# Kernel optimization log

Measured on AMD Instinct MI355X. Metric: run time of the kernel, lower is better.

Reference implementation:

```python
import math
import jax, jax.numpy as jnp
from jax import lax

D_MODEL = 1024
BATCH = 16
SEQ = 256
DEPTH = 2
DEC_BATCH = 2
DEC_SEQ = 2048
PAST_LEN = 256

GRID_W = 64
N_MIXERS = 2
N_ATTN_LAYERS = (DEPTH + 1) // 2
N_SSM_LAYERS = DEPTH // 2
N_HEADS = 16
N_KV_HEADS = 4
HEAD_DIM = D_MODEL // N_HEADS
Q_PER_KV = N_HEADS // N_KV_HEADS
QKV_DIM = (N_HEADS + 2 * N_KV_HEADS) * HEAD_DIM
WINDOW = 128
BLOCK = 128
ATTN_SCALE = HEAD_DIM ** -0.5
ROPE_BASE = 10000.0
GROUP_CH = 16
N_GROUPS = D_MODEL // GROUP_CH
STATE_DIM = 64
D_FF = 4 * D_MODEL
N_MOD = 6
RMS_EPS = 1e-6
NEG_INF = -1e30


def _rmsnorm(x, g):
    x32 = x.astype(jnp.float32)
    y = x32 * lax.rsqrt(jnp.mean(x32 * x32, axis=-1, keepdims=True) + RMS_EPS)
    return (y * g.astype(jnp.float32)).astype(x.dtype)


def _modulation(cvec, w_mod, b_mod):
    return jnp.split(jax.nn.silu(cvec) @ w_mod + b_mod, N_MOD, axis=-1)


def _modulate(x, g, shift, scale):
    return _rmsnorm(x, g) * (1 + scale) + shift


def _mlp(h, w1, w2):
    a = jax.nn.relu(h @ w1)
    return (a * a) @ w2


def _split_qkv(qkv):
    b, l = qkv.shape[:2]
    q = qkv[..., :N_HEADS * HEAD_DIM].reshape(b, l, N_HEADS, HEAD_DIM)
    k = qkv[..., N_HEADS * HEAD_DIM:(N_HEADS + N_KV_HEADS) * HEAD_DIM].reshape(b, l, N_KV_HEADS, HEAD_DIM)
    v = qkv[..., (N_HEADS + N_KV_HEADS) * HEAD_DIM:].reshape(b, l, N_KV_HEADS, HEAD_DIM)
    return q, k, v


def _grid_positions(n_tokens):
    rows = n_tokens // GRID_W
    row = jnp.repeat(jnp.arange(rows, dtype=jnp.float32), GRID_W)
    col = jnp.tile(jnp.arange(GRID_W, dtype=jnp.float32), rows)
    return row, col


def _rotate(x, ang):
    cos = jnp.cos(ang)[None, :, None, :].astype(x.dtype)
    sin = jnp.sin(ang)[None, :, None, :].astype(x.dtype)
    x1, x2 = jnp.split(x, 2, axis=-1)
    return jnp.concatenate([x1 * cos - x2 * sin, x1 * sin + x2 * cos], axis=-1)


def _axial_rope(x, row, col):
    n_freq = HEAD_DIM // 4
    freqs = ROPE_BASE ** (-jnp.arange(n_freq, dtype=jnp.float32) / n_freq)
    half = HEAD_DIM // 2
    return jnp.concatenate([_rotate(x[..., :half], row[:, None] * freqs),
                            _rotate(x[..., half:], col[:, None] * freqs)], axis=-1)


def _sink_column(sink, lead_shape):
    s = sink.astype(jnp.float32).reshape((1,) * (len(lead_shape) - 3) + (N_KV_HEADS, Q_PER_KV, 1, 1))
    return jnp.broadcast_to(s, lead_shape + (1,))


def _context_attention(q, k, v, sink):
    b, l = q.shape[:2]
    nb = l // BLOCK
    qb = q.reshape(b, nb, BLOCK, N_KV_HEADS, Q_PER_KV, HEAD_DIM).transpose(1, 0, 2, 3, 4, 5)

    def one_block(q_blk):
        s = jnp.einsum('bqkgd,bckd->bkgqc', q_blk, k).astype(jnp.float32) * ATTN_SCALE
        logits = jnp.concatenate([s, _sink_column(sink, s.shape[:-1])], axis=-1)
        p = jax.nn.softmax(logits, axis=-1)[..., :-1].astype(v.dtype)
        o = jnp.einsum('bkgqc,bckd->bqkgd', p, v)
        return o.reshape(b, BLOCK, N_HEADS * HEAD_DIM)

    out = lax.map(one_block, qb)
    return out.transpose(1, 0, 2, 3).reshape(b, l, N_HEADS * HEAD_DIM)


def _latent_window_attention(q, k, v, k_ctx, v_ctx, sink):
    b, l = q.shape[:2]
    nb = l // BLOCK
    lc = k_ctx.shape[1]
    pad = ((0, 0), (BLOCK, BLOCK), (0, 0), (0, 0))
    kp = jnp.pad(k, pad).reshape(b, nb + 2, BLOCK, N_KV_HEADS, HEAD_DIM)
    vp = jnp.pad(v, pad).reshape(b, nb + 2, BLOCK, N_KV_HEADS, HEAD_DIM)
    kw = jnp.concatenate([kp[:, :-2], kp[:, 1:-1], kp[:, 2:]], axis=2)
    vw = jnp.concatenate([vp[:, :-2], vp[:, 1:-1], vp[:, 2:]], axis=2)
    qb = q.reshape(b, nb, BLOCK, N_KV_HEADS, Q_PER_KV, HEAD_DIM)
    s_win = jnp.einsum('bnqkgd,bnskd->bnkgqs', qb, kw).astype(jnp.float32) * ATTN_SCALE
    s_ctx = jnp.einsum('bnqkgd,bckd->bnkgqc', qb, k_ctx).astype(jnp.float32) * ATTN_SCALE
    r = jnp.arange(BLOCK)[:, None]
    j = jnp.arange(3 * BLOCK)[None, :]
    band = jnp.abs(j - BLOCK - r) <= WINDOW
    kpos = jnp.arange(nb)[:, None] * BLOCK - BLOCK + jnp.arange(3 * BLOCK)[None, :]
    valid = (kpos >= 0) & (kpos < l)
    mask = (band[None, :, :] & valid[:, None, :])[None, :, None, None]
    logits = jnp.concatenate([jnp.where(mask, s_win, NEG_INF), s_ctx,
                              _sink_column(sink, s_ctx.shape[:-1])], axis=-1)
    p = jax.nn.softmax(logits, axis=-1)
    p_win = p[..., :3 * BLOCK].astype(v.dtype)
    p_ctx = p[..., 3 * BLOCK:3 * BLOCK + lc].astype(v.dtype)
    o = (jnp.einsum('bnkgqs,bnskd->bnqkgd', p_win, vw)
         + jnp.einsum('bnkgqc,bckd->bnqkgd', p_ctx, v_ctx))
    return o.reshape(b, l, N_HEADS * HEAD_DIM)


def _complex_affine_combine(left, right):
    ar1, ai1, br1, bi1 = left
    ar2, ai2, br2, bi2 = right
    return (ar1 * ar2 - ai1 * ai2,
            ar1 * ai2 + ai1 * ar2,
            ar2 * br1 - ai2 * bi1 + br2,
            ar2 * bi1 + ai2 * br1 + bi2)


def _ssm_scan(u, lam_re, lam_im, log_dt, b_re, b_im, s0_re, s0_im, reverse):
    lam_re = lam_re.astype(jnp.float32)
    lam_im = lam_im.astype(jnp.float32)
    dt = jnp.exp(log_dt.astype(jnp.float32))[:, None]
    mag = jnp.exp(lam_re * dt)
    ang = lam_im * dt
    ab_re = mag * jnp.cos(ang)
    ab_im = mag * jnp.sin(ang)
    den = lam_re * lam_re + lam_im * lam_im
    num_re = ab_re - 1.0
    num_im = ab_im
    f_re = (num_re * lam_re + num_im * lam_im) / den
    f_im = (num_im * lam_re - num_re * lam_im) / den
    b_re = b_re.astype(jnp.float32)
    b_im = b_im.astype(jnp.float32)
    bb_re = f_re[..., None] * b_re - f_im[..., None] * b_im
    bb_im = f_re[..., None] * b_im + f_im[..., None] * b_re
    bu_re = jnp.einsum('blgc,gpc->blgp', u, bb_re)
    bu_im = jnp.einsum('blgc,gpc->blgp', u, bb_im)
    if reverse:
        bu_re = jnp.flip(bu_re, axis=1)
        bu_im = jnp.flip(bu_im, axis=1)
    s0_re = s0_re.astype(jnp.float32)
    s0_im = s0_im.astype(jnp.float32)
    first_re = ab_re * s0_re - ab_im * s0_im + bu_re[:, 0]
    first_im = ab_re * s0_im + ab_im * s0_re + bu_im[:, 0]
    bu_re = bu_re.at[:, 0].set(first_re)
    bu_im = bu_im.at[:, 0].set(first_im)
    a_re = jnp.broadcast_to(ab_re, bu_re.shape)
    a_im = jnp.broadcast_to(ab_im, bu_im.shape)
    _, _, s_re, s_im = lax.associative_scan(_complex_affine_combine, (a_re, a_im, bu_re, bu_im), axis=1)
    if reverse:
        s_re = jnp.flip(s_re, axis=1)
        s_im = jnp.flip(s_im, axis=1)
    return s_re, s_im


def _bidir_s5(h, s0, lam_re, lam_im, log_dt, b_re, b_im, c_re, c_im, d_skip, w_a, w_b):
    b, l, _ = h.shape
    u = h.astype(jnp.float32).reshape(b, l, N_GROUPS, GROUP_CH)
    y = u * d_skip.astype(jnp.float32).reshape(N_GROUPS, GROUP_CH)
    states = []
    for d in range(2):
        s_re, s_im = _ssm_scan(u, lam_re[d], lam_im[d], log_dt[d], b_re[d], b_im[d],
                               s0[:, d, 0], s0[:, d, 1], reverse=(d == 1))
        y = (y + jnp.einsum('blgp,gcp->blgc', s_re, c_re[d].astype(jnp.float32))
             - jnp.einsum('blgp,gcp->blgc', s_im, c_im[d].astype(jnp.float32)))
        states.append((s_re, s_im))
    y = jax.nn.gelu(y.reshape(b, l, D_MODEL).astype(h.dtype))
    return (y @ w_a) * jax.nn.sigmoid(y @ w_b), states


def setup_inputs(seed: int = 0) -> dict:
    key = jax.random.key(seed)
    ks = jax.random.split(key, 27)

    def nrm(k, shape, scale=1.0):
        return jax.random.normal(k, shape, jnp.float32) * scale

    lam_n = jnp.arange(STATE_DIM, dtype=jnp.float32)
    lam_re = -0.5 + nrm(ks[14], (N_SSM_LAYERS, 2, N_GROUPS, STATE_DIM), 0.01)
    lam_im = math.pi * lam_n + nrm(ks[15], (N_SSM_LAYERS, 2, N_GROUPS, STATE_DIM), 0.01)
    log_dt = jax.random.uniform(ks[16], (N_SSM_LAYERS, 2, N_GROUPS), jnp.float32,
                                math.log(1e-3), math.log(1e-1))
    return {
        "x_prompt": nrm(ks[0], (BATCH, SEQ, D_MODEL)),
        "x_sample": nrm(ks[1], (DEC_BATCH, DEC_SEQ, D_MODEL)),
        "cache_k": nrm(ks[2], (DEC_BATCH, N_ATTN_LAYERS, PAST_LEN, N_KV_HEADS, HEAD_DIM)),
        "cache_v": nrm(ks[3], (DEC_BATCH, N_ATTN_LAYERS, PAST_LEN, N_KV_HEADS, HEAD_DIM)),
        "state_ssm": nrm(ks[4], (DEC_BATCH, N_SSM_LAYERS, 2, 2, N_GROUPS, STATE_DIM), 0.1),
        "c": nrm(ks[5], (DEC_BATCH, D_MODEL)),
        "c_ctx": nrm(ks[6], (D_MODEL,)),
        "norm1_g": 1.0 + nrm(ks[7], (DEPTH, D_MODEL), 0.01),
        "norm2_g": 1.0 + nrm(ks[8], (DEPTH, D_MODEL), 0.01),
        "w_mod": nrm(ks[9], (DEPTH, D_MODEL, N_MOD * D_MODEL), 0.5 * D_MODEL ** -0.5),
        "b_mod": nrm(ks[10], (DEPTH, N_MOD * D_MODEL), 0.01),
        "w_qkv": nrm(ks[11], (N_ATTN_LAYERS, D_MODEL, QKV_DIM), D_MODEL ** -0.5),
        "w_o": nrm(ks[12], (N_ATTN_LAYERS, N_HEADS * HEAD_DIM, D_MODEL), (N_HEADS * HEAD_DIM) ** -0.5),
        "attn_sink": nrm(ks[13], (N_ATTN_LAYERS, N_HEADS), 0.5),
        "ssm_lam_re": lam_re,
        "ssm_lam_im": lam_im,
        "ssm_log_dt": log_dt,
        "ssm_b_re": nrm(ks[17], (N_SSM_LAYERS, 2, N_GROUPS, STATE_DIM, GROUP_CH), (2 * GROUP_CH) ** -0.5),
        "ssm_b_im": nrm(ks[18], (N_SSM_LAYERS, 2, N_GROUPS, STATE_DIM, GROUP_CH), (2 * GROUP_CH) ** -0.5),
        "ssm_c_re": nrm(ks[19], (N_SSM_LAYERS, 2, N_GROUPS, GROUP_CH, STATE_DIM), STATE_DIM ** -0.5),
        "ssm_c_im": nrm(ks[20], (N_SSM_LAYERS, 2, N_GROUPS, GROUP_CH, STATE_DIM), STATE_DIM ** -0.5),
        "ssm_d": nrm(ks[21], (N_SSM_LAYERS, D_MODEL)),
        "glu_w_a": nrm(ks[22], (N_SSM_LAYERS, D_MODEL, D_MODEL), D_MODEL ** -0.5),
        "glu_w_b": nrm(ks[23], (N_SSM_LAYERS, D_MODEL, D_MODEL), D_MODEL ** -0.5),
        "mlp_w1": nrm(ks[24], (DEPTH, D_MODEL, D_FF), D_MODEL ** -0.5),
        "mlp_w2": nrm(ks[25], (DEPTH, D_FF, D_MODEL), D_FF ** -0.5),
        "final_norm_g": 1.0 + nrm(ks[26], (D_MODEL,), 0.01),
    }


def reference(x_prompt, x_sample, cache_k, cache_v, state_ssm, c, c_ctx,
              norm1_g, norm2_g, w_mod, b_mod, w_qkv, w_o, attn_sink,
              ssm_lam_re, ssm_lam_im, ssm_log_dt, ssm_b_re, ssm_b_im, ssm_c_re, ssm_c_im,
              ssm_d, glu_w_a, glu_w_b, mlp_w1, mlp_w2, final_norm_g):
    xp = x_prompt
    xx = x_sample
    bp = xp.shape[0]
    row, col = _grid_positions(xx.shape[1])
    new_k, new_v, new_s = [], [], []
# ... rest of the reference not shown
```

## Files before the change

kernel.hip:

```cpp
#include <hip/hip_runtime.h>
#include <hip/hip_cooperative_groups.h>
#include <cstdio>
#include <cstdint>
namespace cg = cooperative_groups;

#define LAS __attribute__((address_space(3)))
typedef unsigned short bf16_t;
typedef short bf16x8 __attribute__((ext_vector_type(8)));
typedef float f32x4 __attribute__((ext_vector_type(4)));
typedef float f32x16 __attribute__((ext_vector_type(16)));
typedef float f32x2 __attribute__((ext_vector_type(2)));
typedef unsigned u32x4 __attribute__((ext_vector_type(4)));
typedef unsigned u32x2 __attribute__((ext_vector_type(2)));
typedef __bf16 bf16x2v __attribute__((ext_vector_type(2)));
#define DI __device__ __forceinline__

DI unsigned pk2(float a, float b) { f32x2 v = {a, b}; bf16x2v r = __builtin_convertvector(v, bf16x2v); return __builtin_bit_cast(unsigned, r); }
DI float bf2f(unsigned short u) { return __builtin_bit_cast(float, (unsigned)u << 16); }
DI float wave_sum(float v) {
#pragma unroll
    for (int o = 1; o < 64; o <<= 1) v += __shfl_xor(v, o);
    return v;
}

// ... 65 lines not shown
    if (!S.next(0, cur)) return;
    f32x4 acc[2][2][4][2];
#pragma unroll
    for (int a = 0; a < 2; ++a)
#pragma unroll
        for (int b = 0; b < 2; ++b)
#pragma unroll
            for (int m = 0; m < 4; ++m)
#pragma unroll
                for (int n = 0; n < 2; ++n) acc[a][b][m][n] = (f32x4){0.f, 0.f, 0.f, 0.f};
    bf16x8 At[4][2], B0[2][2], B1[2][2];
    const char* cA = PG8_UA(cur); const char* cB = PG8_UB(cur);
    PG8_STAGE(PG8_SB(0, 0), cB, voffB); PG8_STAGE(PG8_SB(0, 1), cB + hstep, voffB); PG8_STAGE(PG8_SA(0, 0), cA, voffA); PG8_STAGE(PG8_SA(0, 1), cA + hstep, voffA);
    if (wr == 1) PG8_BAR;
    PG8_WAIT_V(2); PG8_BAR;
    PG8_STAGE(PG8_SB(1, 0), cB + kstep, voffB); PG8_STAGE(PG8_SA(1, 0), cA + kstep, voffA); PG8_STAGE(PG8_SB(1, 1), cB + hstep + kstep, voffB);
    PG8_WAIT_V(6); PG8_BAR;
    for (;;) {
        const bool has_next = S.next(ui + 1, nxt);
        const char* nA = has_next ? PG8_UA(nxt) : cA; const char* nB = has_next ? PG8_UB(nxt) : cB;
        for (int t = 0; t < nt; t += 2) {
            const bool last = (t == nt - 2);
            const char* a1 = cA + (size_t)(t + 1) * kstep;
            const char* a2 = last ? nA : cA + (size_t)(t + 2) * kstep; const char* b2 = last ? nB : cB + (size_t)(t + 2) * kstep;
            const char* a3 = a2 + kstep; const char* b3 = b2 + kstep;
            PG8_LDB(B0, 0, 0); PG8_LDB(B1, 0, 1); PG8_SCHED; PG8_LDA(At, 0, 0); PG8_STAGE(PG8_SA(1, 1), a1 + hstep, voffA);
            PG8_WAIT_V(8); PG8_WAIT_L(0); PG8_BAR; PG8_MMA(0, 0, At, B0); PG8_MMA(0, 1, At, B1); PG8_BAR; PG8_SCHED;
            PG8_LDA(At, 0, 1); PG8_STAGE(PG8_SB(0, 0), b2, voffB); PG8_STAGE(PG8_SB(0, 1), b2 + hstep, voffB); PG8_STAGE(PG8_SA(0, 0), a2, voffA);
            PG8_WAIT_V(8); PG8_WAIT_L(0); PG8_BAR; PG8_MMA(1, 0, At, B0); PG8_MMA(1, 1, At, B1); PG8_BAR; PG8_SCHED;
            PG8_LDB(B0, 1, 0); PG8_LDB(B1, 1, 1); PG8_SCHED; PG8_LDA(At, 1, 0); PG8_STAGE(PG8_SA(0, 1), a2 + hstep, voffA);
            PG8_WAIT_V(8); PG8_WAIT_L(0); PG8_BAR; PG8_MMA(0, 0, At, B0); PG8_MMA(0, 1, At, B1); PG8_BAR; PG8_SCHED;
            PG8_LDA(At, 1, 1); PG8_STAGE(PG8_SB(1, 0), b3, voffB); PG8_STAGE(PG8_SB(1, 1), b3 + hstep, voffB); PG8_STAGE(PG8_SA(1, 0), a3, voffA);
            PG8_WAIT_V(8); PG8_WAIT_L(0); PG8_BAR; PG8_MMA(1, 0, At, B0); PG8_MMA(1, 1, At, B1); PG8_BAR; PG8_SCHED;
        }
        if (wr == 0) PG8_BAR;
        E(acc, cur, wr, wc, fr, fq);
        if (!has_next) break;
#pragma unroll
        for (int a = 0; a < 2; ++a)
#pragma unroll
            for (int b = 0; b < 2; ++b)
#pragma unroll
                for (int m = 0; m < 4; ++m)
#pragma unroll
                    for (int n = 0; n < 2; ++n) acc[a][b][m][n] = (f32x4){0.f, 0.f, 0.f, 0.f};
        cur = nxt; cA = nA; cB = nB; ++ui;
        if (wr == 1) PG8_BAR;
    }
    PG8_WAIT_V(0);
    PG8_BAR;
#undef PG8_SA
#undef PG8_SB
#undef PG8_STAGE
#undef PG8_LDA
#undef PG8_LDB
#undef PG8_MMA
#undef PG8_WAIT_V
#undef PG8_WAIT_L
#undef PG8_BAR
#undef PG8_SCHED
#undef PG8_UA
#undef PG8_UB
}

struct EpiRelu2 {
    static constexpr bool PERM = true;
    bf16_t* O; int ldc;
    __device__ __forceinline__ void operator()(const f32x4 (&acc)[2][2][4][2], const Unit& u, int wr, int wc, int fr, int fq) const {
        const int row0 = u.pm * BM + wr * 64 + fr, col0 = u.pn * BM + wc * 32 + 8 * fq;
#pragma unroll
        for (int ai = 0; ai < 2; ++ai)
#pragma unroll
            for (int m = 0; m < 4; ++m) { bf16_t* rowp = O + (size_t)(row0 + ai * HALF + m * 16) * ldc + col0;
#pragma unroll
                for (int bj = 0; bj < 2; ++bj) { f32x4 v0 = acc[ai][bj][m][0], v1 = acc[ai][bj][m][1];
#pragma unroll
                    for (int j = 0; j < 4; ++j) { const float a = fmaxf(v0[j], 0.f), b = fmaxf(v1[j], 0.f); v0[j] = a * a; v1[j] = b * b; }
                    u32x4 w; w.x = pk2(v0[0], v0[1]); w.y = pk2(v0[2], v0[3]); w.z = pk2(v1[0], v1[1]); w.w = pk2(v1[2], v1[3]);
                    *(u32x4*)(rowp + bj * HALF) = w; } }
    }
};
struct EpiResid {
    static constexpr bool PERM = true;
    const float* res0; const float* res1; float* X; float* P1; const float* gate;
    __device__ __forceinline__ void operator()(const f32x4 (&acc)[2][2][4][2], const Unit& u, int wr, int wc, int fr, int fq) const {
        const int vec = u.pm < 16 ? 0 : (u.pm < 24 ? 1 : 2);
        const float* gv_ = gate + vec * 6144; const float* rs = u.pm < 16 ? res0 : res1;
        const int col0 = u.pn * BM + wc * 32 + 8 * fq;
        f32x4 gv[2][2];
#pragma unroll
        for (int bj = 0; bj < 2; ++bj)
#pragma unroll
            for (int n = 0; n < 2; ++n) gv[bj][n] = *(const f32x4*)(gv_ + col0 + bj * HALF + n * 4);
#pragma unroll
        for (int ai = 0; ai < 2; ++ai)
#pragma unroll
            for (int m = 0; m < 4; ++m) { const size_t off = (size_t)(u.pm * BM + ai * HALF + wr * 64 + m * 16 + fr) * D + col0;
#pragma unroll
                for (int bj = 0; bj < 2; ++bj)
#pragma unroll
                    for (int n = 0; n < 2; ++n) { f32x4 o = gv[bj][n] * acc[ai][bj][m][n]; const size_t e = off + bj * HALF + n * 4;
                        if (u.ks == 0) { o += *(const f32x4*)(rs + e); *(f32x4*)(X + e) = o; } else { *(f32x4*)(P1 + e) = o; } } }
    }
};
struct EpiGlu {
    static constexpr bool PERM = true;
    float* X; const float* gate;
    __device__ __forceinline__ void operator()(const f32x4 (&acc)[2][2][4][2], const Unit& u, int wr, int wc, int fr, int fq) const {
        const int vec = u.pm < 16 ? 0 : (u.pm < 24 ? 1 : 2);
        const float* gv_ = gate + vec * 6144;
        const int col0 = u.pn * HALF + wc * 32 + 8 * fq;
        f32x4 gv[2];
#pragma unroll
        for (int n = 0; n < 2; ++n) gv[n] = *(const f32x4*)(gv_ + col0 + n * 4);
#pragma unroll
        for (int ai = 0; ai < 2; ++ai)
#pragma unroll
            for (int m = 0; m < 4; ++m) { const size_t off = (size_t)(u.pm * BM + ai * HALF + wr * 64 + m * 16 + fr) * D + col0;
#pragma unroll
                for (int n = 0; n < 2; ++n) { const f32x4 a = acc[ai][0][m][n], b = acc[ai][1][m][n]; f32x4 o;
#pragma unroll
                    for (int j = 0; j < 4; ++j) o[j] = a[j] / (1.f + __expf(-b[j]));
                    const size_t e = off + n * 4; *(f32x4*)(X + e) = *(const f32x4*)(X + e) + gv[n] * o; } }
    }
};
struct EpiQkv {
    static constexpr bool PERM = false;
    bf16_t* QB; bf16_t* KB; bf16_t* VT; float* outK; float* outV; const float* ropec; const float* ropes;
    __device__ __forceinline__ void operator()(const f32x4 (&acc)[2][2][4][2], const Unit& u, int wr, int wc, int fr, int fq) const {
        const bool lat = u.pm >= 16;
#pragma unroll
        for (int ai = 0; ai < 2; ++ai)
#pragma unroll
            for (int m = 0; m < 4; ++m) {
                const int row = u.pm * BM + ai * HALF + wr * 64 + m * 16 + fr;
                f32x4 cs = {1.f, 1.f, 1.f, 1.f}, sn = {0.f, 0.f, 0.f, 0.f};
                if (lat && u.pn < 5) { const int tp = row & 2047; cs = *(const f32x4*)(ropec + tp * 32 + (wc & 1) * 16 + 4 * fq); sn = *(const f32x4*)(ropes + tp * 32 + (wc & 1) * 16 + 4 * fq); }
#pragma unroll
                for (int bj = 0; bj < 2; ++bj) {
                    f32x4 x1 = acc[ai][bj][m][0], x2 = acc[ai][bj][m][1];
                    const int cl = bj * HALF + wc * 32 + 4 * fq;
                    if (u.pn < 5) {
                        f32x4 y1 = x1 * cs - x2 * sn, y2 = x1 * sn + x2 * cs;
                        if (u.pn < 4) { y1 = y1 * (0.125f * 1.44269504089f); y2 = y2 * (0.125f * 1.44269504089f); }
                        bf16_t* dst = (u.pn < 4) ? (QB + (size_t)row * D + u.pn * BM + cl) : (KB + (size_t)row * 256 + cl);
                        u32x2 w1, w2; w1.x = pk2(y1[0], y1[1]); w1.y = pk2(y1[2], y1[3]); w2.x = pk2(y2[0], y2[1]); w2.y = pk2(y2[2], y2[3]);
                        *(u32x2*)dst = w1; *(u32x2*)(dst + 16) = w2;
                        if (u.pn == 4 && !lat) { *(f32x4*)(outK + (size_t)row * 256 + cl) = x1; *(f32x4*)(outK + (size_t)row * 256 + cl + 16) = x2; }
                    } else {
#pragma unroll
                        for (int j = 0; j < 4; ++j) { VT[(size_t)(cl + j) * KROWS + row] = (bf16_t)(pk2(x1[j], 0.f) & 0xffffu); VT[(size_t)(cl + 16 + j) * KROWS + row] = (bf16_t)(pk2(x2[j], 0.f) & 0xffffu); }
                        if (!lat) { *(f32x4*)(outV + (size_t)row * 256 + cl) = x1; *(f32x4*)(outV + (size_t)row * 256 + cl + 16) = x2; }
                    }
                }
            }
    }
};
}

DI void transpose_item(const float* W, int K, int N, bf16_t* WT, int k0, int n0, int drow0, LAS float* scr, int lane) {
#pragma unroll 8
    for (int i = 0; i < 32; ++i) { const int kk = 2 * i + (lane >> 5); scr[kk * 33 + (lane & 31)] = W[(size_t)(k0 + kk) * N + n0 + (lane & 31)]; }
    asm volatile("" ::: "memory");
    const int c = lane & 7;
#pragma unroll
    for (int j = 0; j < 4; ++j) { const int n = (lane >> 3) + 8 * j; const LAS float* s = scr + (8 * c) * 33 + n;
        u32x4 o; o.x = pk2(s[0 * 33], s[1 * 33]); o.y = pk2(s[2 * 33], s[3 * 33]); o.z = pk2(s[4 * 33], s[5 * 33]); o.w = pk2(s[6 * 33], s[7 * 33]);
        *(u32x4*)(WT + (size_t)(drow0 + n) * K + k0 + 8 * c) = o; }
    asm volatile("" ::: "memory");
}
DI void transpose_mat(const float* W, int K, int N, bf16_t* WT, int item, LAS float* scr, int lane, int glu  ) {
    const int nblk = N / 32, kb = item / nblk, nb = item % nblk, n0 = 32 * nb;
    int drow0 = n0;
    if (glu) drow0 = 256 * (n0 >> 7) + (n0 & 127) + (glu == 2 ? 128 : 0);
    transpose_item(W, K, N, WT, 64 * kb, n0, drow0, scr, lane);
}

DI void prep_phase(const Params& P, LAS unsigned char* lds) {
    const int tid = threadIdx.x, wid = tid >> 6, lane = tid & 63, G = gridDim.x, bid = blockIdx.x;
    unsigned char* ws = P.ws;
    if (bid < 192) {
        LAS float* sl = (LAS float*)lds;
        LAS float* red = (LAS float*)(lds + 12288);
        for (int e = tid; e < 3072; e += 512) { const int v = e >> 10, k = e & 1023; const float x = (v == 0) ? P.in[6][k] : P.in[5][(v - 1) * 1024 + k]; sl[e] = x / (1.f + __expf(-x)); }
        __syncthreads();
        const int l = bid / 96, n0 = (bid % 96) * 64, cq = lane & 15, kr = lane >> 4;
        const float* wm = P.in[9] + (size_t)l * 1024 * 6144 + n0 + 4 * cq;
        f32x4 a0 = {0.f, 0.f, 0.f, 0.f}, a1 = a0, a2 = a0;
#pragma unroll 8
        for (int i = 0; i < 32; ++i) { const int k = 128 * wid + 4 * i + kr; const f32x4 w = *(const f32x4*)(wm + (size_t)k * 6144);
            a0 += w * sl[k]; a1 += w * sl[1024 + k]; a2 += w * sl[2048 + k]; }
#pragma unroll
        for (int j = 0; j < 4; ++j) { a0[j] += __shfl_xor(a0[j], 16); a0[j] += __shfl_xor(a0[j], 32); a1[j] += __shfl_xor(a1[j], 16); a1[j] += __shfl_xor(a1[j], 32); a2[j] += __shfl_xor(a2[j], 16); a2[j] += __shfl_xor(a2[j], 32); }
        if (kr == 0) { *(LAS f32x4*)(red + (wid * 3 + 0) * 64 + 4 * cq) = a0; *(LAS f32x4*)(red + (wid * 3 + 1) * 64 + 4 * cq) = a1; *(LAS f32x4*)(red + (wid * 3 + 2) * 64 + 4 * cq) = a2; }
        __syncthreads();
        if (tid < 192) { const int v = tid >> 6, cc = tid & 63; float s = P.in[10][l * 6144 + n0 + cc];
#pragma unroll
            for (int w = 0; w < 8; ++w) s += red[(w * 3 + v) * 64 + cc];
            ((float*)(ws + WS_MOD))[(l * 3 + v) * 6144 + n0 + cc] = s; }
    }
    {
        LAS float* scr = (LAS float*)(lds + 32768 + wid * 8704);
        const int gw = bid * 8 + wid, NGW = G * 8;
        constexpr int I_QKV = 16 * 48, I_O = 16 * 32, I_G = 16 * 32, I_1 = 16 * 128, I_2 = 64 * 32;
        constexpr int NIT = I_QKV + I_O + 2 * I_G + 2 * I_1 + 2 * I_2;
        for (int it = gw; it < NIT; it += NGW) {
            int r = it;
            if (r < I_QKV) { transpose_mat(P.in[11], 1024, 1536, (bf16_t*)(ws + WS_WQKV), r, scr, lane, 0); continue; } r -= I_QKV;
            if (r < I_O) { transpose_mat(P.in[12], 1024, 1024, (bf16_t*)(ws + WS_WO), r, scr, lane, 0); continue; } r -= I_O;
            if (r < I_G) { transpose_mat(P.in[22], 1024, 1024, (bf16_t*)(ws + WS_WGLU), r, scr, lane, 1); continue; } r -= I_G;
            if (r < I_G) { transpose_mat(P.in[23], 1024, 1024, (bf16_t*)(ws + WS_WGLU), r, scr, lane, 2); continue; } r -= I_G;
            if (r < 2 * I_1) { const int l = r / I_1; transpose_mat(P.in[24] + (size_t)l * D * FF, 1024, 4096, (bf16_t*)(ws + WS_W1) + (size_t)l * D * FF, r % I_1, scr, lane, 0); continue; } r -= 2 * I_1;
            { const int l = r / I_2; transpose_mat(P.in[25] + (size_t)l * D * FF, 4096, 1024, (bf16_t*)(ws + WS_W2) + (size_t)l * D * FF, r % I_2, scr, lane, 0); }
        }
    }
    const int gt = bid * 512 + tid, NGT = G * 512;
    for (int e = gt; e < 2 * 256 * 256; e += NGT) {
        const int tok = e >> 8, c = e & 255;
        ((bf16_t*)(ws + WS_KB))[(size_t)(T + tok) * 256 + c] = (bf16_t)(pk2(P.in[2][e], 0.f) & 0xffffu);
    }
    for (int e = gt; e < 2 * 256 * 256; e += NGT) {
        const int c = e >> 9, tok = e & 511;
        ((bf16_t*)(ws + WS_VT))[(size_t)c * KROWS + T + tok] = (bf16_t)(pk2(P.in[3][tok * 256 + c], 0.f) & 0xffffu);
    }
    for (int e = gt; e < 2048 * 32; e += NGT) {
        const int tp = e >> 5, k = e & 31, f = k & 15; const float pos = (k >> 4) ? (float)(tp & 63) : (float)(tp >> 6);
        const float freq = powf(10000.f, -(float)f / 16.f); const float ang = pos * freq;
        ((float*)(ws + WS_ROPE))[e] = cosf(ang); ((float*)(ws + WS_ROPE))[2048 * 32 + e] = sinf(ang);
    }
    for (int e = gt; e < 2 * 64 * 64; e += NGT) {
        const int dg = e >> 6, p = e & 63;
        const float dt = expf(P.in[16][dg]), lre = P.in[14][e], lim = P.in[15][e];
        const float mag = expf(lre * dt), ang = lim * dt; const float are = mag * cosf(ang), aim = mag * sinf(ang);
        const float den = lre * lre + lim * lim, nre = are - 1.f, nim = aim;
        const float fre = (nre * lre + nim * lim) / den, fim = (nim * lre - nre * lim) / den;
        ((float*)(ws + WS_ABAR))[e * 2] = are; ((float*)(ws + WS_ABAR))[e * 2 + 1] = aim;
        bf16_t* bbm = (bf16_t*)(ws + WS_BBM) + (size_t)dg * 128 * 16; bf16_t* ccm = (bf16_t*)(ws + WS_CCM) + (size_t)dg * 16 * 128;
        for (int c = 0; c < 16; ++c) {
            const float br = P.in[17][(size_t)e * 16 + c], bi = P.in[18][(size_t)e * 16 + c];
            bbm[p * 16 + c] = (bf16_t)(pk2(fre * br - fim * bi, 0.f) & 0xffffu);
            bbm[(64 + p) * 16 + c] = (bf16_t)(pk2(fre * bi + fim * br, 0.f) & 0xffffu);
            const float cr = P.in[19][((size_t)dg * 16 + c) * 64 + p], ci = P.in[20][((size_t)dg * 16 + c) * 64 + p];
            const int k = 4 * (p & 31) + 2 * (p >> 5);
            ccm[c * 128 + k] = (bf16_t)(pk2(cr, 0.f) & 0xffffu); ccm[c * 128 + k + 1] = (bf16_t)(pk2(-ci, 0.f) & 0xffffu);
        }
    }
}

template <int MODE>
DI void norm_phase(const Params& P, const float* gain, const float* modl, int sh_off, int sc_off) {
    const int tid = threadIdx.x, wid = tid >> 6, lane = tid & 63;
    float* X = (float*)(P.ws + WS_X); const float* P1 = (const float*)(P.ws + WS_P1); bf16_t* HB = (bf16_t*)(P.ws + WS_HB);
    for (int row = blockIdx.x * 8 + wid; row < T; row += gridDim.x * 8) {
        const float* src = (MODE == 0) ? (row < TCTX ? P.in[0] + (size_t)row * D : P.in[1] + (size_t)(row - TCTX) * D) : X + (size_t)row * D;
        f32x4 v[4]; float ss = 0.f;
#pragma unroll
        for (int j = 0; j < 4; ++j) { v[j] = *(const f32x4*)(src + 4 * lane + 256 * j);
            if (MODE >= 2) { v[j] += *(const f32x4*)(P1 + (size_t)row * D + 4 * lane + 256 * j); if (MODE == 2) *(f32x4*)(X + (size_t)row * D + 4 * lane + 256 * j) = v[j]; }
            ss += (v[j][0] * v[j][0] + v[j][1] * v[j][1]) + (v[j][2] * v[j][2] + v[j][3] * v[j][3]); }
        const float rinv = rsqrtf(wave_sum(ss) * (1.f / D) + 1e-6f);
        if (MODE == 3) {
#pragma unroll
            for (int j = 0; j < 4; ++j) { const f32x4 g = *(const f32x4*)(gain + 4 * lane + 256 * j); *(f32x4*)(P.out + (size_t)row * D + 4 * lane + 256 * j) = v[j] * rinv * g; }
        } else {
            const int vec = row < TCTX ? 0 : (row < TCTX + LLAT ? 1 : 2); const float* mv = modl + vec * 6144;
#pragma unroll
            for (int j = 0; j < 4; ++j) { const int c = 4 * lane + 256 * j; const f32x4 g = *(const f32x4*)(gain + c), sc = *(const f32x4*)(mv + sc_off + c), sh = *(const f32x4*)(mv + sh_off + c);
                const f32x4 h = (v[j] * rinv * g) * (sc + 1.f) + sh; u32x2 w; w.x = pk2(h[0], h[1]); w.y = pk2(h[2], h[3]); *(u32x2*)(HB + (size_t)row * D + c) = w; }
        }
    }
}

DI void attn_phase(const Params& P, LAS unsigned char* lds) {
    const int tid = threadIdx.x, wid = tid >> 6, lane = tid & 63, r = lane & 15, g4 = lane >> 4;
    const bf16_t* QB = (const bf16_t*)(P.ws + WS_QB); const bf16_t* KB = (const bf16_t*)(P.ws + WS_KB); const bf16_t* VT = (const bf16_t*)(P.ws + WS_VT); bf16_t* OB = (bf16_t*)(P.ws + WS_OB);
    const float LOG2E = 1.44269504089f;
    const int lrow = tid >> 3, lch = tid & 7;
    for (int u = blockIdx.x; u < 1024; u += gridDim.x) {
        int h, tok0, win0, nwin, ctx0, ipos0; bool lat;
        if (u < 512) { const int b = u >> 5; h = (u >> 1) & 15; const int n = u & 1; tok0 = 256 * b + 128 * n; win0 = 0; nwin = 0; ctx0 = 256 * b; lat = false; ipos0 = 0; }
        else { const int v = u - 512, b = v >> 8; h = (v >> 4) & 15; const int n = v & 15; const int tb = TCTX + LLAT * b; tok0 = tb + 128 * n;
            const int j0 = (128 * n - 128) < 0 ? 0 : (128 * n - 128), j1 = (128 * n + 256) > LLAT ? LLAT : (128 * n + 256);
            win0 = tb + j0; nwin = (j1 - j0) >> 6; ctx0 = T + 256 * b; lat = true; ipos0 = 128 * n - j0; }
        const int kvh = h >> 2, ntile = nwin + 4;
        const bf16_t* qp = QB + (size_t)(tok0 + 16 * wid + r) * D + h * 64 + 8 * g4;
        const bf16x8 qb0 = *(const bf16x8*)qp, qb1 = *(const bf16x8*)(qp + 32);
        float m_run = P.in[13][h] * LOG2E, l_run = (g4 == 0) ? 1.f : 0.f;
        f32x4 o[4];
#pragma unroll
        for (int dt = 0; dt < 4; ++dt) o[dt] = (f32x4){0.f, 0.f, 0.f, 0.f};
        const int iq = ipos0 + 16 * wid + r;
        u32x4 kreg, vreg;
        { const int tk = (0 < nwin) ? win0 : ctx0;
          kreg = *(const u32x4*)(KB + (size_t)(tk + lrow) * 256 + kvh * 64 + lch * 8); vreg = *(const u32x4*)(VT + (size_t)(kvh * 64 + lrow) * KROWS + tk + lch * 8); }
        *(LAS u32x4*)(lds + lrow * 144 + lch * 16) = kreg; *(LAS u32x4*)(lds + 9216 + lrow * 144 + lch * 16) = vreg;
        __syncthreads();
        for (int t = 0; t < ntile; ++t) {
            LAS unsigned char* Kb = lds + (t & 1) * 18432; LAS unsigned char* Vb = Kb + 9216;
            if (t + 1 < ntile) { const int tk = (t + 1 < nwin) ? win0 + 64 * (t + 1) : ctx0 + 64 * (t + 1 - nwin);
                kreg = *(const u32x4*)(KB + (size_t)(tk + lrow) * 256 + kvh * 64 + lch * 8); vreg = *(const u32x4*)(VT + (size_t)(kvh * 64 + lrow) * KROWS + tk + lch * 8); }
            int cls = 0;
            if (lat && t < nwin) { const int iq0 = ipos0 + 16 * wid, dmin = 64 * t - (iq0 + 15), dmax = 64 * t + 63 - iq0; cls = (dmax < -128 || dmin > 128) ? 2 : ((dmin >= -128 && dmax <= 128) ? 0 : 1); }
            if (cls != 2) {
            f32x4 s[4];
#pragma unroll
            for (int kt = 0; kt < 4; ++kt) {
                const bf16x8 a0 = *(const LAS bf16x8*)(Kb + (16 * kt + r) * 144 + g4 * 16), a1 = *(const LAS bf16x8*)(Kb + (16 * kt + r) * 144 + 64 + g4 * 16);
                f32x4 z = {0.f, 0.f, 0.f, 0.f};
                z = __builtin_amdgcn_mfma_f32_16x16x32_bf16(a0, qb0, z, 0, 0, 0);
                s[kt] = __builtin_amdgcn_mfma_f32_16x16x32_bf16(a1, qb1, z, 0, 0, 0);
            }
            float mx = -3.0e38f;
            if (cls == 1) {
#pragma unroll
                for (int kt = 0; kt < 4; ++kt)
#pragma unroll
                    for (int i = 0; i < 4; ++i) { const int dj = 64 * t + 16 * kt + 4 * g4 + i - iq; if (dj > 128 || dj < -128) s[kt][i] = -1.0e30f; }
            }
#pragma unroll
            for (int kt = 0; kt < 4; ++kt)
#pragma unroll
                for (int i = 0; i < 4; ++i) mx = fmaxf(mx, s[kt][i]);
            mx = fmaxf(mx, __shfl_xor(mx, 16)); mx = fmaxf(mx, __shfl_xor(mx, 32));
            const float mnew = fmaxf(m_run, mx), alpha = __builtin_amdgcn_exp2f(m_run - mnew); m_run = mnew;
            float ls = 0.f;
#pragma unroll
            for (int kt = 0; kt < 4; ++kt)
#pragma unroll
                for (int i = 0; i < 4; ++i) { const float p = __builtin_amdgcn_exp2f(s[kt][i] - mnew); s[kt][i] = p; ls += p; }
            l_run = l_run * alpha + ls;
#pragma unroll
            for (int dt = 0; dt < 4; ++dt) o[dt] *= alpha;
            u32x4 pw01, pw23;
            pw01.x = pk2(s[0][0], s[0][1]); pw01.y = pk2(s[0][2], s[0][3]); pw01.z = pk2(s[1][0], s[1][1]); pw01.w = pk2(s[1][2], s[1][3]);
            pw23.x = pk2(s[2][0], s[2][1]); pw23.y = pk2(s[2][2], s[2][3]); pw23.z = pk2(s[3][0], s[3][1]); pw23.w = pk2(s[3][2], s[3][3]);
            const bf16x8 pb01 = __builtin_bit_cast(bf16x8, pw01), pb23 = __builtin_bit_cast(bf16x8, pw23);
#pragma unroll
            for (int dt = 0; dt < 4; ++dt) {
                const LAS unsigned char* vr = Vb + (16 * dt + r) * 144 + g4 * 8;
                u32x4 va; const u32x2 l0 = *(const LAS u32x2*)(vr), h0 = *(const LAS u32x2*)(vr + 32), l1 = *(const LAS u32x2*)(vr + 64), h1 = *(const LAS u32x2*)(vr + 96);
                va.x = l0.x; va.y = l0.y; va.z = h0.x; va.w = h0.y;
// ... 190 lines not shown
#define XB_TOPGEN   3392
#define XCD_BAR_WORDS 3456
#define XB_SPIN_CAP (1u << 18)
DI unsigned xb_ld(unsigned* p)              { return __hip_atomic_load(p, __ATOMIC_RELAXED, __HIP_MEMORY_SCOPE_AGENT); }
DI unsigned xb_add(unsigned* p, unsigned v) { return __hip_atomic_fetch_add(p, v, __ATOMIC_RELAXED, __HIP_MEMORY_SCOPE_AGENT); }
DI unsigned xb_xcc_id() { return (unsigned)__builtin_amdgcn_s_getreg((3 << 11) | 20) & 0xFu; }
#define XB_SPIN(cond, bar) do { unsigned _sp = 0; while (cond) { __builtin_amdgcn_s_sleep(1); \
    if ((++_sp & 255u) == 0u) { if (xb_ld(&(bar)[XB_TMO])) break; if (_sp > XB_SPIN_CAP) { atomicAdd(&(bar)[XB_TMO], 1u); break; } } } } while (0)
struct XcdBarrier { unsigned* bar; unsigned x; volatile LAS unsigned* st; };
DI XcdBarrier xcd_barrier_post(unsigned* bar, volatile LAS unsigned* st) {
    XcdBarrier b; b.bar = bar; b.x = xb_xcc_id(); b.st = st;
    if (threadIdx.x == 0) (void)xb_add(&bar[XB_XCNT(b.x)], 1u);
    return b;
}
DI void xcd_barrier_complete(unsigned* bar, unsigned x, unsigned& nloc, unsigned& nx) {
    const unsigned G = gridDim.x * gridDim.y * gridDim.z;
    unsigned sum, cnt, mine, sp = 0u;
    for (;;) {
        sum = 0u; cnt = 0u; mine = 0u;
#pragma unroll
        for (unsigned j = 0; j < 16; ++j) { const unsigned c = xb_ld(&bar[XB_XCNT(j)]); sum += c; cnt += (c > 0u) ? 1u : 0u; mine = (j == x) ? c : mine; }
        if (sum == G) break;
        __builtin_amdgcn_s_sleep(1);
        if ((++sp & 255u) == 0u) { if (xb_ld(&bar[XB_TMO])) break; if (sp > XB_SPIN_CAP) { atomicAdd(&bar[XB_TMO], 1u); break; } }
    }
    nloc = mine > 0u ? mine : 1u; nx = cnt > 0u ? cnt : 1u;
}
DI void xcd_barrier(const XcdBarrier& b) {
    asm volatile("s_waitcnt vmcnt(0)" ::: "memory");
    __syncthreads();
    if (threadIdx.x == 0) {
        unsigned* bar = b.bar;
        __builtin_amdgcn_s_waitcnt(0);
        unsigned nloc = b.st[0], nx = b.st[1];
        if (nloc == 0u) { xcd_barrier_complete(bar, b.x, nloc, nx); b.st[0] = nloc; b.st[1] = nx; }
        const unsigned old = xb_add(&bar[XB_XSUB(b.x)], 1u);
        const unsigned gen = old / nloc;
        if (old + 1u == (gen + 1u) * nloc) {
            __builtin_amdgcn_fence(__ATOMIC_RELEASE, "agent");
            asm volatile("s_waitcnt vmcnt(0)" ::: "memory");
            const unsigned og = xb_add(&bar[XB_TOP], 1u);
            const unsigned tg = og / nx;
            if (og + 1u == (tg + 1u) * nx) xb_add(&bar[XB_TOPGEN], 1u);
            else XB_SPIN(xb_ld(&bar[XB_TOPGEN]) == tg, bar);
            __builtin_amdgcn_fence(__ATOMIC_ACQUIRE, "agent");
            xb_add(&bar[XB_XGEN(b.x)], 1u);
            asm volatile("s_waitcnt vmcnt(0)" ::: "memory");
        } else {
            XB_SPIN(xb_ld(&bar[XB_XGEN(b.x)]) == gen, bar);
            __builtin_amdgcn_fence(__ATOMIC_ACQUIRE, "agent");
            asm volatile("s_waitcnt vmcnt(0)" ::: "memory");
        }
    }
    __syncthreads();
}

constexpr int NPHASE = 16;
#ifndef REPMASK
#define REPMASK 0
#endif
#ifndef EXTRA_SYNCS
#define EXTRA_SYNCS 0
#endif
constexpr int LDS_BYTES = 147456;
__global__ void __launch_bounds__(512, 2) fwd_kernel(Params P) {
    extern __shared__ __attribute__((aligned(16))) unsigned char lds_raw[];
    LAS unsigned char* lds = (LAS unsigned char*)lds_raw;
    cg::grid_group grid = cg::this_grid();
    unsigned char* ws = P.ws;
    const float* MOD = (const float*)(ws + WS_MOD);
    const int lo = P.ph_lo, hi = P.ph_hi, G = gridDim.x;
    volatile LAS unsigned* MISC = (volatile LAS unsigned*)(lds + 131072);
    if (threadIdx.x < 64) MISC[threadIdx.x] = 0u;
    __syncthreads();
    XcdBarrier bar = xcd_barrier_post((unsigned*)ws, MISC + 8);
    if (hi < 0) grid.sync();
#define IN(k) (lo <= (k) && (k) < hi)
#define SYNC(k) do { if (IN(k) && IN((k) + 1)) { xcd_barrier(bar); } } while (0)
#define PHASE(k, ...) do { if (IN(k)) { __VA_ARGS__; if ((REPMASK >> (k)) & 1) { xcd_barrier(bar); __VA_ARGS__; } } SYNC(k); } while (0)
#define GEMM_QKV { pg8::Gemm g{(const bf16_t*)(ws + WS_HB), (const bf16_t*)(ws + WS_WQKV), D, D}; pg8::StaticOrder S; S.init(T, NQKV, 1, G, blockIdx.x); \
        pg8::EpiQkv E{(bf16_t*)(ws + WS_QB), (bf16_t*)(ws + WS_KB), (bf16_t*)(ws + WS_VT), P.out + OUT_K, P.out + OUT_V, (const float*)(ws + WS_ROPE), (const float*)(ws + WS_ROPE) + 2048 * 32}; \
        pg8::gemm_phase(lds, g, S, E); }
#define GEMM_WO { pg8::Gemm g{(const bf16_t*)(ws + WS_OB), (const bf16_t*)(ws + WS_WO), D, D / 2}; pg8::StaticOrder S; S.init(T, D, 2, G, blockIdx.x); \
        pg8::EpiResid E{P.in[0], P.in[1] - (size_t)TCTX * D, (float*)(ws + WS_X), (float*)(ws + WS_P1), MOD + 2048}; \
        pg8::gemm_phase(lds, g, S, E); }
#define GEMM_MLP1(l) { pg8::Gemm g{(const bf16_t*)(ws + WS_HB), (const bf16_t*)(ws + WS_W1) + (size_t)(l) * D * FF, D, D}; pg8::StaticOrder S; S.init(T, FF, 1, G, blockIdx.x); \
        pg8::EpiRelu2 E{(bf16_t*)(ws + WS_AB), FF}; pg8::gemm_phase(lds, g, S, E); }
#define GEMM_MLP2(l) { pg8::Gemm g{(const bf16_t*)(ws + WS_AB), (const bf16_t*)(ws + WS_W2) + (size_t)(l) * D * FF, FF, FF / 2}; pg8::StaticOrder S; S.init(T, D, 2, G, blockIdx.x); \
        pg8::EpiResid E{(const float*)(ws + WS_X), (const float*)(ws + WS_X), (float*)(ws + WS_X), (float*)(ws + WS_P1), MOD + (l) * 3 * 6144 + 5120}; \
        pg8::gemm_phase(lds, g, S, E); }
#define GEMM_GLU { pg8::Gemm g{(const bf16_t*)(ws + WS_QB), (const bf16_t*)(ws + WS_WGLU), D, D}; pg8::StaticOrder S; S.init(T, 2 * D, 1, G, blockIdx.x); \
        pg8::EpiGlu E{(float*)(ws + WS_X), MOD + 3 * 6144 + 2048}; pg8::gemm_phase(lds, g, S, E); }
    PHASE(0, prep_phase(P, lds));
    for (int x = 0; x < EXTRA_SYNCS; ++x) xcd_barrier(bar);
    PHASE(1, norm_phase<0>(P, P.in[7], MOD, 0, 1024));
    PHASE(2, GEMM_QKV);
    PHASE(3, attn_phase(P, lds));
    PHASE(4, GEMM_WO);
    PHASE(5, norm_phase<2>(P, P.in[8], MOD, 3072, 4096));
    PHASE(6, GEMM_MLP1(0));
    PHASE(7, GEMM_MLP2(0));
    PHASE(8, norm_phase<2>(P, P.in[7] + D, MOD + 3 * 6144, 0, 1024));
    PHASE(9, ssm_pass1(P));
    PHASE(10, ssm_pass3(P, lds));
    PHASE(11, GEMM_GLU);
    PHASE(12, norm_phase<1>(P, P.in[8] + D, MOD + 3 * 6144, 3072, 4096));
    PHASE(13, GEMM_MLP1(1));
    PHASE(14, GEMM_MLP2(1));
    PHASE(15, norm_phase<3>(P, P.in[26], MOD, 0, 0));
#undef IN
}

#ifndef MK_MULTI
#define MK_MULTI 0
#endif
extern "C" void kernel_launch(void* const* d_in, const int* in_sizes, int n_in, void* d_out, int out_size, void* d_ws, size_t ws_size, hipStream_t stream) {
    static int grid = 0;
    if (grid == 0) {
        int dev = 0, cus = 0, per_cu = 0;
        hipGetDevice(&dev);
        hipDeviceGetAttribute(&cus, hipDeviceAttributeMultiprocessorCount, dev);
        hipFuncSetAttribute((const void*)fwd_kernel, hipFuncAttributeMaxDynamicSharedMemorySize, LDS_BYTES);
        hipOccupancyMaxActiveBlocksPerMultiprocessor(&per_cu, (const void*)fwd_kernel, 512, LDS_BYTES);
        if (per_cu < 1) { fprintf(stderr, "occupancy query gave %d\n", per_cu); per_cu = 1; }
        if (per_cu > 1) per_cu = 1;
        grid = cus * per_cu;
        if (grid > 256) grid = 256;
    }
    (void)hipMemsetAsync(d_ws, 0, 16384, stream);
    Params p{};
    for (int i = 0; i < 27; ++i) p.in[i] = (const float*)d_in[i];
    p.out = (float*)d_out; p.ws = (unsigned char*)d_ws;
#if MK_MULTI
    for (int k = 0; k < NPHASE; ++k) { p.ph_lo = k; p.ph_hi = k + 1; hipLaunchKernelGGL(fwd_kernel, dim3(grid), dim3(512), LDS_BYTES, stream, p); }
#else
    p.ph_lo = 0; p.ph_hi = NPHASE;
    void* args[] = {&p};
    hipError_t e = hipLaunchCooperativeKernel((const void*)fwd_kernel, dim3(grid), dim3(512), args, LDS_BYTES, stream);
    if (e != hipSuccess) fprintf(stderr, "cooperative launch failed: %s (grid %d)\n", hipGetErrorString(e), grid);
#endif
}
```

Before: 694.0 us.

## Store split-K partials in bf16 and defer their reduction into later epilogues

The second split-K partial of the residual GEMMs is now stored as bf16 in two ping-pong buffers instead of fp32. It is folded in later, either in the next residual or GLU epilogue or in the norm phase, instead of being written back into X in the norm phase. This halves partial-sum traffic and removes the X write-back in norm mode 2, at the cost of bf16 rounding on half the K-reduction. The prep-phase modulation GEMV is also batched to issue 16 loads at once, and the SSM B/C discretisation loop is spread across 16x more threads.

```diff
diff --git a/kernel.hip b/kernel.hip
--- a/kernel.hip
+++ b/kernel.hip
@@ -171,7 +171,7 @@
 };
 struct EpiResid {
     static constexpr bool PERM = true;
-    const float* res0; const float* res1; float* X; float* P1; const float* gate;
+    const float* res0; const float* res1; float* X; bf16_t* P1; const float* gate; const bf16_t* Pin;
     __device__ __forceinline__ void operator()(const f32x4 (&acc)[2][2][4][2], const Unit& u, int wr, int wc, int fr, int fq) const {
         const int vec = u.pm < 16 ? 0 : (u.pm < 24 ? 1 : 2);
         const float* gv_ = gate + vec * 6144; const float* rs = u.pm < 16 ? res0 : res1;
@@ -186,15 +186,20 @@
 #pragma unroll
             for (int m = 0; m < 4; ++m) { const size_t off = (size_t)(u.pm * BM + ai * HALF + wr * 64 + m * 16 + fr) * D + col0;
 #pragma unroll
-                for (int bj = 0; bj < 2; ++bj)
-#pragma unroll
-                    for (int n = 0; n < 2; ++n) { f32x4 o = gv[bj][n] * acc[ai][bj][m][n]; const size_t e = off + bj * HALF + n * 4;
-                        if (u.ks == 0) { o += *(const f32x4*)(rs + e); *(f32x4*)(X + e) = o; } else { *(f32x4*)(P1 + e) = o; } } }
+                for (int bj = 0; bj < 2; ++bj) {
+                    const size_t e = off + bj * HALF;
+                    f32x4 o0 = gv[bj][0] * acc[ai][bj][m][0], o1 = gv[bj][1] * acc[ai][bj][m][1];
+                    if (u.ks == 0) { o0 += *(const f32x4*)(rs + e); o1 += *(const f32x4*)(rs + e + 4);
+                        if (Pin) { const u32x4 pw = *(const u32x4*)(Pin + e);
+                            o0[0] += __builtin_bit_cast(float, pw.x << 16); o0[1] += __builtin_bit_cast(float, pw.x & 0xffff0000u); o0[2] += __builtin_bit_cast(float, pw.y << 16); o0[3] += __builtin_bit_cast(float, pw.y & 0xffff0000u);
+                            o1[0] += __builtin_bit_cast(float, pw.z << 16); o1[1] += __builtin_bit_cast(float, pw.z & 0xffff0000u); o1[2] += __builtin_bit_cast(float, pw.w << 16); o1[3] += __builtin_bit_cast(float, pw.w & 0xffff0000u); }
+                        *(f32x4*)(X + e) = o0; *(f32x4*)(X + e + 4) = o1; }
+                    else { u32x4 w; w.x = pk2(o0[0], o0[1]); w.y = pk2(o0[2], o0[3]); w.z = pk2(o1[0], o1[1]); w.w = pk2(o1[2], o1[3]); *(u32x4*)(P1 + e) = w; } } }
     }
 };
 struct EpiGlu {
     static constexpr bool PERM = true;
-    float* X; const float* gate;
+    float* X; const float* gate; const bf16_t* Pin;
     __device__ __forceinline__ void operator()(const f32x4 (&acc)[2][2][4][2], const Unit& u, int wr, int wc, int fr, int fq) const {
         const int vec = u.pm < 16 ? 0 : (u.pm < 24 ? 1 : 2);
         const float* gv_ = gate + vec * 6144;
@@ -210,7 +215,9 @@
                 for (int n = 0; n < 2; ++n) { const f32x4 a = acc[ai][0][m][n], b = acc[ai][1][m][n]; f32x4 o;
 #pragma unroll
                     for (int j = 0; j < 4; ++j) o[j] = a[j] / (1.f + __expf(-b[j]));
-                    const size_t e = off + n * 4; *(f32x4*)(X + e) = *(const f32x4*)(X + e) + gv[n] * o; } }
+                    const size_t e = off + n * 4; f32x4 xo = *(const f32x4*)(X + e) + gv[n] * o;
+                    { const u32x2 pw = *(const u32x2*)(Pin + e); xo[0] += __builtin_bit_cast(float, pw.x << 16); xo[1] += __builtin_bit_cast(float, pw.x & 0xffff0000u); xo[2] += __builtin_bit_cast(float, pw.y << 16); xo[3] += __builtin_bit_cast(float, pw.y & 0xffff0000u); }
+                    *(f32x4*)(X + e) = xo; } }
     }
 };
 struct EpiQkv {
@@ -276,9 +283,12 @@
         const int l = bid / 96, n0 = (bid % 96) * 64, cq = lane & 15, kr = lane >> 4;
         const float* wm = P.in[9] + (size_t)l * 1024 * 6144 + n0 + 4 * cq;
         f32x4 a0 = {0.f, 0.f, 0.f, 0.f}, a1 = a0, a2 = a0;
-#pragma unroll 8
-        for (int i = 0; i < 32; ++i) { const int k = 128 * wid + 4 * i + kr; const f32x4 w = *(const f32x4*)(wm + (size_t)k * 6144);
-            a0 += w * sl[k]; a1 += w * sl[1024 + k]; a2 += w * sl[2048 + k]; }
+#pragma unroll
+        for (int hb = 0; hb < 2; ++hb) { f32x4 wv[16];
+#pragma unroll
+            for (int i = 0; i < 16; ++i) wv[i] = *(const f32x4*)(wm + (size_t)(128 * wid + 4 * (16 * hb + i) + kr) * 6144);
+#pragma unroll
+            for (int i = 0; i < 16; ++i) { const int k = 128 * wid + 4 * (16 * hb + i) + kr; a0 += wv[i] * sl[k]; a1 += wv[i] * sl[1024 + k]; a2 += wv[i] * sl[2048 + k]; } }
 #pragma unroll
         for (int j = 0; j < 4; ++j) { a0[j] += __shfl_xor(a0[j], 16); a0[j] += __shfl_xor(a0[j], 32); a1[j] += __shfl_xor(a1[j], 16); a1[j] += __shfl_xor(a1[j], 32); a2[j] += __shfl_xor(a2[j], 16); a2[j] += __shfl_xor(a2[j], 32); }
         if (kr == 0) { *(LAS f32x4*)(red + (wid * 3 + 0) * 64 + 4 * cq) = a0; *(LAS f32x4*)(red + (wid * 3 + 1) * 64 + 4 * cq) = a1; *(LAS f32x4*)(red + (wid * 3 + 2) * 64 + 4 * cq) = a2; }
@@ -317,35 +327,35 @@
         const float freq = powf(10000.f, -(float)f / 16.f); const float ang = pos * freq;
         ((float*)(ws + WS_ROPE))[e] = cosf(ang); ((float*)(ws + WS_ROPE))[2048 * 32 + e] = sinf(ang);
     }
-    for (int e = gt; e < 2 * 64 * 64; e += NGT) {
-        const int dg = e >> 6, p = e & 63;
+    for (int idx = gt; idx < 2 * 64 * 64 * 16; idx += NGT) {
+        const int e = idx >> 4, c = idx & 15, dg = e >> 6, p = e & 63;
         const float dt = expf(P.in[16][dg]), lre = P.in[14][e], lim = P.in[15][e];
         const float mag = expf(lre * dt), ang = lim * dt; const float are = mag * cosf(ang), aim = mag * sinf(ang);
         const float den = lre * lre + lim * lim, nre = are - 1.f, nim = aim;
         const float fre = (nre * lre + nim * lim) / den, fim = (nim * lre - nre * lim) / den;
-        ((float*)(ws + WS_ABAR))[e * 2] = are; ((float*)(ws + WS_ABAR))[e * 2 + 1] = aim;
+        if (c == 0) { ((float*)(ws + WS_ABAR))[e * 2] = are; ((float*)(ws + WS_ABAR))[e * 2 + 1] = aim; }
         bf16_t* bbm = (bf16_t*)(ws + WS_BBM) + (size_t)dg * 128 * 16; bf16_t* ccm = (bf16_t*)(ws + WS_CCM) + (size_t)dg * 16 * 128;
-        for (int c = 0; c < 16; ++c) {
-            const float br = P.in[17][(size_t)e * 16 + c], bi = P.in[18][(size_t)e * 16 + c];
-            bbm[p * 16 + c] = (bf16_t)(pk2(fre * br - fim * bi, 0.f) & 0xffffu);
-            bbm[(64 + p) * 16 + c] = (bf16_t)(pk2(fre * bi + fim * br, 0.f) & 0xffffu);
-            const float cr = P.in[19][((size_t)dg * 16 + c) * 64 + p], ci = P.in[20][((size_t)dg * 16 + c) * 64 + p];
-            const int k = 4 * (p & 31) + 2 * (p >> 5);
-            ccm[c * 128 + k] = (bf16_t)(pk2(cr, 0.f) & 0xffffu); ccm[c * 128 + k + 1] = (bf16_t)(pk2(-ci, 0.f) & 0xffffu);
-        }
+        const float br = P.in[17][idx], bi = P.in[18][idx];
+        bbm[p * 16 + c] = (bf16_t)(pk2(fre * br - fim * bi, 0.f) & 0xffffu);
+        bbm[(64 + p) * 16 + c] = (bf16_t)(pk2(fre * bi + fim * br, 0.f) & 0xffffu);
+        const float cr = P.in[19][((size_t)dg * 16 + c) * 64 + p], ci = P.in[20][((size_t)dg * 16 + c) * 64 + p];
+        const int k = 4 * (p & 31) + 2 * (p >> 5);
+        ccm[c * 128 + k] = (bf16_t)(pk2(cr, 0.f) & 0xffffu); ccm[c * 128 + k + 1] = (bf16_t)(pk2(-ci, 0.f) & 0xffffu);
     }
 }
 
 template <int MODE>
-DI void norm_phase(const Params& P, const float* gain, const float* modl, int sh_off, int sc_off) {
+DI void norm_phase(const Params& P, const float* gain, const float* modl, int sh_off, int sc_off, const bf16_t* P1) {
     const int tid = threadIdx.x, wid = tid >> 6, lane = tid & 63;
-    float* X = (float*)(P.ws + WS_X); const float* P1 = (const float*)(P.ws + WS_P1); bf16_t* HB = (bf16_t*)(P.ws + WS_HB);
+    float* X = (float*)(P.ws + WS_X); bf16_t* HB = (bf16_t*)(P.ws + WS_HB);
     for (int row = blockIdx.x * 8 + wid; row < T; row += gridDim.x * 8) {
         const float* src = (MODE == 0) ? (row < TCTX ? P.in[0] + (size_t)row * D : P.in[1] + (size_t)(row - TCTX) * D) : X + (size_t)row * D;
         f32x4 v[4]; float ss = 0.f;
 #pragma unroll
         for (int j = 0; j < 4; ++j) { v[j] = *(const f32x4*)(src + 4 * lane + 256 * j);
-            if (MODE >= 2) { v[j] += *(const f32x4*)(P1 + (size_t)row * D + 4 * lane + 256 * j); if (MODE == 2) *(f32x4*)(X + (size_t)row * D + 4 * lane + 256 * j) = v[j]; }
+            if (MODE >= 2) { const u32x2 pw = *(const u32x2*)(P1 + (size_t)row * D + 4 * lane + 256 * j);
+                v[j][0] += __builtin_bit_cast(float, pw.x << 16); v[j][1] += __builtin_bit_cast(float, pw.x & 0xffff0000u); v[j][2] += __builtin_bit_cast(float, pw.y << 16); v[j][3] += __builtin_bit_cast(float, pw.y & 0xffff0000u);
+                }
             ss += (v[j][0] * v[j][0] + v[j][1] * v[j][1]) + (v[j][2] * v[j][2] + v[j][3] * v[j][3]); }
         const float rinv = rsqrtf(wave_sum(ss) * (1.f / D) + 1e-6f);
         if (MODE == 3) {
@@ -702,32 +712,33 @@
         pg8::EpiQkv E{(bf16_t*)(ws + WS_QB), (bf16_t*)(ws + WS_KB), (bf16_t*)(ws + WS_VT), P.out + OUT_K, P.out + OUT_V, (const float*)(ws + WS_ROPE), (const float*)(ws + WS_ROPE) + 2048 * 32}; \
         pg8::gemm_phase(lds, g, S, E); }
 #define GEMM_WO { pg8::Gemm g{(const bf16_t*)(ws + WS_OB), (const bf16_t*)(ws + WS_WO), D, D / 2}; pg8::StaticOrder S; S.init(T, D, 2, G, blockIdx.x); \
-        pg8::EpiResid E{P.in[0], P.in[1] - (size_t)TCTX * D, (float*)(ws + WS_X), (float*)(ws + WS_P1), MOD + 2048}; \
+        pg8::EpiResid E{P.in[0], P.in[1] - (size_t)TCTX * D, (float*)(ws + WS_X), P1A, MOD + 2048, nullptr}; \
         pg8::gemm_phase(lds, g, S, E); }
 #define GEMM_MLP1(l) { pg8::Gemm g{(const bf16_t*)(ws + WS_HB), (const bf16_t*)(ws + WS_W1) + (size_t)(l) * D * FF, D, D}; pg8::StaticOrder S; S.init(T, FF, 1, G, blockIdx.x); \
         pg8::EpiRelu2 E{(bf16_t*)(ws + WS_AB), FF}; pg8::gemm_phase(lds, g, S, E); }
 #define GEMM_MLP2(l) { pg8::Gemm g{(const bf16_t*)(ws + WS_AB), (const bf16_t*)(ws + WS_W2) + (size_t)(l) * D * FF, FF, FF / 2}; pg8::StaticOrder S; S.init(T, D, 2, G, blockIdx.x); \
-        pg8::EpiResid E{(const float*)(ws + WS_X), (const float*)(ws + WS_X), (float*)(ws + WS_X), (float*)(ws + WS_P1), MOD + (l) * 3 * 6144 + 5120}; \
+        pg8::EpiResid E{(const float*)(ws + WS_X), (const float*)(ws + WS_X), (float*)(ws + WS_X), (l) ? P1A : P1B, MOD + (l) * 3 * 6144 + 5120, (l) ? (const bf16_t*)nullptr : (const bf16_t*)P1A}; \
         pg8::gemm_phase(lds, g, S, E); }
 #define GEMM_GLU { pg8::Gemm g{(const bf16_t*)(ws + WS_QB), (const bf16_t*)(ws + WS_WGLU), D, D}; pg8::StaticOrder S; S.init(T, 2 * D, 1, G, blockIdx.x); \
-        pg8::EpiGlu E{(float*)(ws + WS_X), MOD + 3 * 6144 + 2048}; pg8::gemm_phase(lds, g, S, E); }
+        pg8::EpiGlu E{(float*)(ws + WS_X), MOD + 3 * 6144 + 2048, P1B}; pg8::gemm_phase(lds, g, S, E); }
     PHASE(0, prep_phase(P, lds));
     for (int x = 0; x < EXTRA_SYNCS; ++x) xcd_barrier(bar);
-    PHASE(1, norm_phase<0>(P, P.in[7], MOD, 0, 1024));
+    bf16_t* const P1A = (bf16_t*)(ws + WS_P1); bf16_t* const P1B = P1A + (size_t)T * D;
+    PHASE(1, norm_phase<0>(P, P.in[7], MOD, 0, 1024, nullptr));
     PHASE(2, GEMM_QKV);
     PHASE(3, attn_phase(P, lds));
     PHASE(4, GEMM_WO);
-    PHASE(5, norm_phase<2>(P, P.in[8], MOD, 3072, 4096));
+    PHASE(5, norm_phase<2>(P, P.in[8], MOD, 3072, 4096, P1A));
     PHASE(6, GEMM_MLP1(0));
     PHASE(7, GEMM_MLP2(0));
-    PHASE(8, norm_phase<2>(P, P.in[7] + D, MOD + 3 * 6144, 0, 1024));
+    PHASE(8, norm_phase<2>(P, P.in[7] + D, MOD + 3 * 6144, 0, 1024, P1B));
     PHASE(9, ssm_pass1(P));
     PHASE(10, ssm_pass3(P, lds));
     PHASE(11, GEMM_GLU);
-    PHASE(12, norm_phase<1>(P, P.in[8] + D, MOD + 3 * 6144, 3072, 4096));
+    PHASE(12, norm_phase<1>(P, P.in[8] + D, MOD + 3 * 6144, 3072, 4096, nullptr));
     PHASE(13, GEMM_MLP1(1));
     PHASE(14, GEMM_MLP2(1));
-    PHASE(15, norm_phase<3>(P, P.in[26], MOD, 0, 0));
+    PHASE(15, norm_phase<3>(P, P.in[26], MOD, 0, 0, P1A));
 #undef IN
 }
 
```

Result: faster. 665.8 us (-4.1%).
